# Kernel tuning notes

Measured on AMD Instinct MI355X. Metric: run time of the kernel, lower is better.

The kernel has to match this reference:

```python
import jax, jax.numpy as jnp
from jax import lax
import numpy as np

D_MODEL = 1024
BATCH = 2
SEQ = 8192
DEPTH = 1
DEC_BATCH = 8
DEC_SEQ = 32
PAST_LEN = 4096

CHUNK = 64
Q_BLOCK = 128
H_A = 8
NOPE = 64
ROPE = 32
DV = 64
Q_RANK = 384
KV_RANK = 256
ROPE_BASE = 10000.0
H_B = 8
D_HB = 64
D_FF = 2816
CONV_W = 3
EPS = 1e-6
NEG = -1e30
MLA_SCALE = (NOPE + ROPE) ** -0.5
SB_SCALE = D_HB ** -0.5
IN_SPLITS = [int(v) for v in np.cumsum([Q_RANK, KV_RANK, ROPE, H_B * D_HB, H_B * D_HB, H_B * D_HB, D_MODEL])]
N_IN = Q_RANK + KV_RANK + ROPE + 3 * H_B * D_HB + 2 * D_MODEL


def rms_norm(x, g):
    xf = x.astype(jnp.float32)
    y = xf * lax.rsqrt(jnp.mean(xf * xf, axis=-1, keepdims=True) + EPS)
    return (y * g.astype(jnp.float32)).astype(x.dtype)


def rope_tables(pos, dtype):
    inv = ROPE_BASE ** (-jnp.arange(0, ROPE, 2, dtype=jnp.float32) / ROPE)
    ang = pos.astype(jnp.float32)[:, None] * inv[None, :]
    return jnp.cos(ang).astype(dtype), jnp.sin(ang).astype(dtype)


def apply_rope(x, cos, sin):
    x1, x2 = x[..., :ROPE // 2], x[..., ROPE // 2:]
    return jnp.concatenate([x1 * cos - x2 * sin, x2 * cos + x1 * sin], axis=-1)


def mixer_inputs(h, pos, w_in, g_q_lat, w_uq, g_kv_lat):
    B, T, _ = h.shape
    p = h @ w_in
    q_lat, c_kv, k_r, q_b, k_b, v_b, g_a, g_b = jnp.split(p, IN_SPLITS, axis=-1)
    q = (rms_norm(q_lat, g_q_lat) @ w_uq).reshape(B, T, H_A, NOPE + ROPE)
    cos, sin = rope_tables(pos, h.dtype)
    q_nope = q[..., :NOPE]
    q_rope = apply_rope(q[..., NOPE:], cos[:, None, :], sin[:, None, :])
    k_rope = apply_rope(k_r, cos, sin)
    c_kv = rms_norm(c_kv, g_kv_lat)
    shp = (B, T, H_B, D_HB)
    return (q_nope, q_rope, c_kv, k_rope, q_b.reshape(shp), k_b.reshape(shp), v_b.reshape(shp),
            jax.nn.sigmoid(g_a), jax.nn.sigmoid(g_b))


def expand_latent(c_kv, w_uk, w_uv):
    B, S, _ = c_kv.shape
    return (c_kv @ w_uk).reshape(B, S, H_A, NOPE), (c_kv @ w_uv).reshape(B, S, H_A, DV)


def mla_attend(q_nope, q_rope, qpos, k_nope, k_rope, v, kpos):
    s = (jnp.einsum('bqhd,bshd->bhqs', q_nope, k_nope)
         + jnp.einsum('bqhr,bsr->bhqs', q_rope, k_rope)).astype(jnp.float32) * MLA_SCALE
    mask = (kpos[None, :] // CHUNK) <= (qpos[:, None] // CHUNK)
    p = jax.nn.softmax(jnp.where(mask, s, NEG), axis=-1)
    return jnp.einsum('bhqs,bshd->bqhd', p.astype(v.dtype), v)


def sb_attend(q, qpos, k, v, kpos):
    z = jnp.einsum('bqhd,bshd->bhqs', q, k).astype(jnp.float32) * SB_SCALE
    mask = kpos[None, :] < qpos[:, None]
    sp = jnp.where(mask, jax.nn.softplus(z), 0.0)
    later = lax.cumsum(sp, axis=3, reverse=True) - sp
    a = jnp.where(mask, jnp.exp(jax.nn.log_sigmoid(z) - later), 0.0)
    return jnp.einsum('bhqs,bshd->bqhd', a.astype(v.dtype), v)


def sweep_query_blocks(attend, qs, qpos, kvs, kpos):
    B, T = qs[0].shape[:2]
    nb = T // Q_BLOCK
    qs_b = tuple(jnp.moveaxis(q.reshape((B, nb, Q_BLOCK) + q.shape[2:]), 1, 0) for q in qs)
    qpos_b = qpos.reshape(nb, Q_BLOCK)

    def body(args):
        return attend(*args[:-1], args[-1], *kvs, kpos)

    out = lax.map(body, qs_b + (qpos_b,))
    return jnp.moveaxis(out, 0, 1).reshape((B, T) + out.shape[3:])


def conv_ffn(h, conv_state, w_up, conv_w, conv_b, w_down):
    T = h.shape[1]
    u = h @ w_up
    u_ext = jnp.concatenate([conv_state, u], axis=1)
    y = conv_b
    for i in range(CONV_W):
        y = y + conv_w[i] * u_ext[:, i:i + T]
    a, b = jnp.split(y, 2, axis=-1)
    return (jax.nn.gelu(a, approximate=True) * b) @ w_down, u_ext[:, T:]


def encoder_layer(x, c, pos, past, w_ada, b_ada, g_pre_mix, g_post_mix, g_pre_ffn, g_post_ffn,
                  w_in, g_q_lat, w_uq, g_kv_lat, w_uk, w_uv, w_proj_a, w_proj_b, w_out,
                  w_up, conv_w, conv_b, w_down):
    B, T, _ = x.shape
    ada = jax.nn.silu(c) @ w_ada + b_ada
    sh1, sc1, gt1, sh2, sc2, gt2 = [a[:, None, :] for a in jnp.split(ada, 6, axis=-1)]
    h = rms_norm(x, g_pre_mix) * (1 + sc1) + sh1
    q_nope, q_rope, c_kv, k_rope, q_b, k_b, v_b, g_a, g_b = mixer_inputs(h, pos, w_in, g_q_lat, w_uq, g_kv_lat)
    if past is None:
        k_nope, v_a = expand_latent(c_kv, w_uk, w_uv)
        o_a = sweep_query_blocks(mla_attend, (q_nope, q_rope), pos, (k_nope, k_rope, v_a), pos)
        o_b = sweep_query_blocks(sb_attend, (q_b,), pos, (k_b, v_b), pos)
        conv_state = jnp.zeros((B, CONV_W - 1, 2 * D_FF), x.dtype)
    else:
        past_ckv, past_krope, past_k, past_v, conv_state = past
        kpos = jnp.arange(past_ckv.shape[1] + T, dtype=jnp.int32)
        k_nope, v_a = expand_latent(jnp.concatenate([past_ckv, c_kv], axis=1), w_uk, w_uv)
        o_a = mla_attend(q_nope, q_rope, pos, k_nope, jnp.concatenate([past_krope, k_rope], axis=1), v_a, kpos)
        o_b = sb_attend(q_b, pos, jnp.concatenate([past_k, k_b], axis=1),
                        jnp.concatenate([past_v, v_b], axis=1), kpos)
    merged = (g_a * (o_a.reshape(B, T, H_A * DV) @ w_proj_a)
              + g_b * (o_b.reshape(B, T, H_B * D_HB) @ w_proj_b))
    x = x + gt1 * rms_norm(merged @ w_out, g_post_mix)
    h2 = rms_norm(x, g_pre_ffn) * (1 + sc2) + sh2
    f, new_conv = conv_ffn(h2, conv_state, w_up, conv_w, conv_b, w_down)
    x = x + gt2 * rms_norm(f, g_post_ffn)
    return x, (c_kv, k_rope, k_b, v_b, new_conv)


def setup_inputs(seed: int = 0) -> dict:
    key = jax.random.key(seed)
    ks = iter(jax.random.split(key, 40))
    nrm = lambda shape, s=1.0: jax.random.normal(next(ks), shape, jnp.float32) * s
    gain = lambda n: 1.0 + nrm((DEPTH, n), 0.05)
    L = DEPTH
    return {
        "x_prompt": nrm((BATCH, SEQ, D_MODEL)),
        "x_sample": nrm((DEC_BATCH, DEC_SEQ, D_MODEL)),
        "cache_mla_ckv": nrm((L, DEC_BATCH, PAST_LEN, KV_RANK)),
        "cache_mla_krope": nrm((L, DEC_BATCH, PAST_LEN, ROPE)),
        "cache_sb_k": nrm((L, DEC_BATCH, PAST_LEN, H_B, D_HB)),
        "cache_sb_v": nrm((L, DEC_BATCH, PAST_LEN, H_B, D_HB)),
        "state_ffn_conv": nrm((L, DEC_BATCH, CONV_W - 1, 2 * D_FF)),
        "c_prompt": nrm((BATCH, D_MODEL)),
        "c_sample": nrm((DEC_BATCH, D_MODEL)),
        "w_ada": nrm((L, D_MODEL, 6 * D_MODEL), D_MODEL ** -0.5),
        "b_ada": nrm((L, 6 * D_MODEL), 0.01),
        "g_pre_mix": gain(D_MODEL),
        "g_post_mix": gain(D_MODEL),
        "g_pre_ffn": gain(D_MODEL),
        "g_post_ffn": gain(D_MODEL),
        "w_in": nrm((L, D_MODEL, N_IN), D_MODEL ** -0.5),
        "g_q_lat": gain(Q_RANK),
        "w_uq": nrm((L, Q_RANK, H_A * (NOPE + ROPE)), Q_RANK ** -0.5),
        "g_kv_lat": gain(KV_RANK),
        "w_uk": nrm((L, KV_RANK, H_A * NOPE), KV_RANK ** -0.5),
        "w_uv": nrm((L, KV_RANK, H_A * DV), KV_RANK ** -0.5),
        "w_proj_a": nrm((L, H_A * DV, D_MODEL), (H_A * DV) ** -0.5),
        "w_proj_b": nrm((L, H_B * D_HB, D_MODEL), (H_B * D_HB) ** -0.5),
        "w_out": nrm((L, D_MODEL, D_MODEL), D_MODEL ** -0.5),
        "w_up": nrm((L, D_MODEL, 2 * D_FF), D_MODEL ** -0.5),
        "conv_w": nrm((L, CONV_W, 2 * D_FF), CONV_W ** -0.5),
        "conv_b": nrm((L, 2 * D_FF), 0.01),
        "w_down": nrm((L, D_FF, D_MODEL), D_FF ** -0.5),
    }


def reference(x_prompt, x_sample, cache_mla_ckv, cache_mla_krope, cache_sb_k, cache_sb_v, state_ffn_conv,
              c_prompt, c_sample, w_ada, b_ada, g_pre_mix, g_post_mix, g_pre_ffn, g_post_ffn,
              w_in, g_q_lat, w_uq, g_kv_lat, w_uk, w_uv, w_proj_a, w_proj_b, w_out,
              w_up, conv_w, conv_b, w_down):
    past_len = cache_mla_ckv.shape[2]
    pos_p = jnp.arange(x_prompt.shape[1], dtype=jnp.int32)
    pos_s = past_len + jnp.arange(x_sample.shape[1], dtype=jnp.int32)
    xp, xs = x_prompt, x_sample
    st_p = [[] for _ in range(5)]
    st_s = [[] for _ in range(5)]
    for l in range(DEPTH):
        w = (w_ada[l], b_ada[l], g_pre_mix[l], g_post_mix[l], g_pre_ffn[l], g_post_ffn[l],
             w_in[l], g_q_lat[l], w_uq[l], g_kv_lat[l], w_uk[l], w_uv[l], w_proj_a[l], w_proj_b[l], w_out[l],
             w_up[l], conv_w[l], conv_b[l], w_down[l])
        xp, sp = encoder_layer(xp, c_prompt, pos_p, None, *w)
        past = (cache_mla_ckv[l], cache_mla_krope[l], cache_sb_k[l], cache_sb_v[l], state_ffn_conv[l])
        xs, ss = encoder_layer(xs, c_sample, pos_s, past, *w)
        for i in range(5):
            st_p[i].append(sp[i])
            st_s[i].append(ss[i])
    p_ckv, p_kr, p_k, p_v, p_conv = [jnp.stack(a, axis=0) for a in st_p]
    s_ckv, s_kr, s_k, s_v, s_conv = [jnp.stack(a, axis=0) for a in st_s]
    return (xp, xs, p_ckv, p_kr, p_k, p_v, p_conv, s_ckv, s_kr, s_k, s_v, s_conv)
```

## Files before the change

kernel.hip:

```cpp
#include <hip/hip_runtime.h>
#include <hip/hip_cooperative_groups.h>
#include <stdint.h>
#include <stdio.h>
#include <string.h>
namespace cg = cooperative_groups;

typedef unsigned short bf16_t;
typedef short bf16x8 __attribute__((ext_vector_type(8)));
typedef short s16x4 __attribute__((ext_vector_type(4)));
typedef float f32x2 __attribute__((ext_vector_type(2)));
typedef float f32x4 __attribute__((ext_vector_type(4)));
typedef float f32x16 __attribute__((ext_vector_type(16)));
typedef unsigned u32x2 __attribute__((ext_vector_type(2)));
typedef unsigned u32x4 __attribute__((ext_vector_type(4)));
typedef __bf16 bf2_t __attribute__((ext_vector_type(2)));
#define DI __device__ __forceinline__

constexpr int DM = 1024, TP = 8192, MP = 16384, MS = 256, MT = 16640, PAST = 4096, SKEYS = 4128, SKP = 4160;
constexpr int KVROWS = MP + 8 * SKEYS;
constexpr int KVROWS_PAD = KVROWS + 64;
constexpr int DFF = 2816, DFF2 = 5632;
constexpr float EPS = 1e-6f;
constexpr float LOG2E = 1.4426950408889634f, LN2 = 0.6931471805599453f;
constexpr int NTHREADS = 512;
constexpr int LDS_BYTES = 131072 + 4096;
constexpr long O_Y = 0, O_CKV_P = 17039360, O_KR_P = 21233664, O_SBK_P = 21757952, O_SBV_P = 30146560, O_CONV_P = 38535168,
               O_CKV_S = 38557696, O_KR_S = 38623232, O_SBK_S = 38631424, O_SBV_S = 38762496, O_CONV_S = 38893568;

struct TJob { const float* src; const float* kscale; bf16_t* dst; int lds, coff, ldd, Klen, Nlen, zero, tile0, pad; };
constexpr int NTJ = 22;

struct Params {
    const float *x_p, *x_s, *c_ckv, *c_kr, *c_sbk, *c_sbv, *c_conv, *c_p, *c_s;
    const float *w_ada, *b_ada, *g_pre_mix, *g_post_mix, *g_pre_ffn, *g_post_ffn, *g_kv, *conv_w, *conv_b;
    float* out;
    bf16_t *WupT, *WdownT, *WinT, *WgT, *WuqT, *WukvT, *WpaT, *WpbT, *WoutT;
    float* ropeT; float* ada; unsigned* ctr; unsigned* bar;
    bf16_t *h, *o, *qlat, *latent, *krope, *kb, *vbT_p, *vbT_s, *qb, *q, *kva, *vaT_p, *vaT_s, *gates, *merged, *m2, *h2, *u, *g, *f;
    TJob tj[NTJ]; int ntj_tiles; int phase_lo, phase_hi, pad0;
};

#define LAS __attribute__((address_space(3)))
typedef const Params __attribute__((address_space(4))) * KP;
DI KP kparams() { KP p = (KP)__builtin_amdgcn_kernarg_segment_ptr(); asm volatile("" : "+s"(p)); return p; }
DI int otid() { int t = threadIdx.x; asm volatile("" : "+v"(t)); return t; }
DI int obid() { int b = blockIdx.x; asm volatile("" : "+s"(b)); return b; }
DI int ogrid() { int g = gridDim.x; asm volatile("" : "+s"(g)); return g; }
DI unsigned pk2(float a, float b) { f32x2 f = {a, b}; bf2_t r = __builtin_convertvector(f, bf2_t); return __builtin_bit_cast(unsigned, r); }
DI float bf_lo(unsigned u) { return __uint_as_float(u << 16); }
DI float bf_hi(unsigned u) { return __uint_as_float(u & 0xffff0000u); }
DI int kvrow_of(int row) { if (row < MP) return row; const int r = row - MP; return MP + (r >> 5) * SKEYS + PAST + (r & 31); }
DI int pos_of(int row) { return row < MP ? (row & (TP - 1)) : PAST + ((row - MP) & 31); }
DI int ada_b(int row) { return row < MP ? (row >> 13) : 2 + ((row - MP) >> 5); }
DI float sigmoidf_(float x) { return 1.0f / (1.0f + __expf(-x)); }

constexpr int BM = 256, BK = 64, HALF = 128, HT = HALF * BK;
DI int lds_byte(int r, int c) { int st = (r >> 4) * 2 + (c >> 5), rr = r & 15, cc = c & 31, ob = rr * 64 + cc * 2; return st * 1024 + (ob ^ (((ob >> 9) & 1) << 5)); }
DI void stage_rc(int b, int& R, int& C) { int st = b / 1024, sb = b % 1024, swz = sb ^ (((sb >> 9) & 1) << 5); R = (st >> 1) * 16 + swz / 64; C = (st & 1) * 32 + (swz % 64) / 2; }

enum { E_INPROJ = 0, E_GATE, E_UQ, E_UKV, E_PROJA, E_PROJB, E_PLAIN, E_UP };
struct GemmDesc { const bf16_t* A; const bf16_t* Bt; bf16_t* C; int lda, ldb, ldc, K, nM, nN, epi, start; };

DI void gemm_kloop(const char* cA, const char* cB, unsigned lda2, unsigned ldb2, int nt, LAS char* lds, f32x4 (&acc)[2][2][4][2]) {
    const int tid = otid(), wid = __builtin_amdgcn_readfirstlane(tid >> 6), lane = tid & 63, wr = wid >> 2, wc = wid & 3, fr = lane & 15, fq = lane >> 4;
    unsigned voffA[2], voffB[2];
#pragma unroll
    for (int i = 0; i < 2; ++i) { int R, C; stage_rc(tid * 16 + i * 8192, R, C); voffA[i] = (unsigned)R * lda2 + (unsigned)C * 2u; voffB[i] = (unsigned)R * ldb2 + (unsigned)C * 2u; }
    const size_t kstep = 128, hA = (size_t)HALF * lda2, hB = (size_t)HALF * ldb2;
    const unsigned ldsw = (unsigned)wid * 1024u;
    const int aoff = lds_byte(wr * 64 + fr, fq * 8), boff = lds_byte(wc * 32 + fr, fq * 8);
    constexpr int HTB = HT * 2;
#define SA(b, h) (((b) * 2 + (h)) * HTB)
#define SB(b, h) ((4 + (b) * 2 + (h)) * HTB)
#define STAGE(bufoff, gbase, voff) do { _Pragma("unroll") for (int _i = 0; _i < 2; ++_i) \
    __builtin_amdgcn_global_load_lds((const unsigned*)((const char*)(gbase) + (voff)[_i]), (LAS unsigned*)(lds + (bufoff) + ldsw + _i * 8192), 16, 0, 0); } while (0)
#define LDA(dst, b, h) do { _Pragma("unroll") for (int m = 0; m < 4; ++m) _Pragma("unroll") for (int k = 0; k < 2; ++k) dst[m][k] = *(const LAS bf16x8*)(lds + SA(b, h) + aoff + m * 2048 + k * 1024); } while (0)
#define LDB(dst, b, h) do { _Pragma("unroll") for (int n = 0; n < 2; ++n) _Pragma("unroll") for (int k = 0; k < 2; ++k) dst[n][k] = *(const LAS bf16x8*)(lds + SB(b, h) + boff + n * 2048 + k * 1024); } while (0)
#define MMA(ai, bj, At, Bt_) do { __builtin_amdgcn_s_setprio(1); _Pragma("unroll") for (int m = 0; m < 4; ++m) _Pragma("unroll") for (int n = 0; n < 2; ++n) _Pragma("unroll") for (int k = 0; k < 2; ++k) \
      acc[ai][bj][m][n] = __builtin_amdgcn_mfma_f32_16x16x32_bf16(Bt_[n][k], At[m][k], acc[ai][bj][m][n], 0, 0, 0); \
    __builtin_amdgcn_s_setprio(0); } while (0)
#define WAIT_V(n) asm volatile("s_waitcnt vmcnt(" #n ")" ::: "memory")
#define WAIT_L(n) asm volatile("s_waitcnt lgkmcnt(" #n ")" ::: "memory")
#define BAR __builtin_amdgcn_s_barrier()
#define SCHED __builtin_amdgcn_sched_barrier(0)
#pragma unroll
    for (int a = 0; a < 2; ++a)
#pragma unroll
        for (int b = 0; b < 2; ++b)
#pragma unroll
            for (int m = 0; m < 4; ++m)
#pragma unroll
                for (int n = 0; n < 2; ++n) acc[a][b][m][n] = (f32x4){0.f, 0.f, 0.f, 0.f};
    bf16x8 At[4][2], B0[2][2], B1[2][2];
    STAGE(SB(0, 0), cB, voffB); STAGE(SA(0, 0), cA, voffA); STAGE(SB(0, 1), cB + hB, voffB); STAGE(SA(0, 1), cA + hA, voffA);
    if (wr == 1) BAR;
    WAIT_V(4); BAR;
    STAGE(SB(1, 0), cB + kstep, voffB); STAGE(SA(1, 0), cA + kstep, voffA); STAGE(SB(1, 1), cB + hB + kstep, voffB);
    WAIT_V(6); BAR;
    for (int t = 0; t < nt - 2; t += 2) {
        const char* a1 = cA + (size_t)(t + 1) * kstep; const char* a2 = a1 + kstep; const char* a3 = a2 + kstep;
        const char* b2 = cB + (size_t)(t + 2) * kstep; const char* b3 = b2 + kstep;
        LDB(B0, 0, 0); SCHED; LDA(At, 0, 0); STAGE(SA(1, 1), a1 + hA, voffA);
        WAIT_L(8); BAR; WAIT_L(0); MMA(0, 0, At, B0); BAR; SCHED;
        LDB(B1, 0, 1); STAGE(SB(0, 0), b2, voffB);
        BAR; WAIT_L(0); MMA(0, 1, At, B1); BAR;
        LDA(At, 0, 1); STAGE(SA(0, 0), a2, voffA);
        BAR; WAIT_L(0); MMA(1, 0, At, B0); BAR; SCHED;
        STAGE(SB(0, 1), b2 + hB, voffB);
        WAIT_V(6); BAR; MMA(1, 1, At, B1); BAR;
        LDB(B0, 1, 0); SCHED; LDA(At, 1, 0); STAGE(SA(0, 1), a2 + hA, voffA);
        WAIT_L(8); BAR; WAIT_L(0); MMA(0, 0, At, B0); BAR; SCHED;
        LDB(B1, 1, 1); STAGE(SB(1, 0), b3, voffB);
        BAR; WAIT_L(0); MMA(0, 1, At, B1); BAR;
        LDA(At, 1, 1); STAGE(SA(1, 0), a3, voffA);
        BAR; WAIT_L(0); MMA(1, 0, At, B0); BAR; SCHED;
        STAGE(SB(1, 1), b3 + hB, voffB);
        WAIT_V(6); BAR; MMA(1, 1, At, B1); BAR;
    }
    { LDB(B0, 0, 0); LDA(At, 0, 0); STAGE(SA(1, 1), cA + (size_t)(nt - 1) * kstep + hA, voffA);
      BAR; WAIT_L(0); MMA(0, 0, At, B0); BAR;
      LDB(B1, 0, 1); BAR; WAIT_L(0); MMA(0, 1, At, B1); BAR;
      LDA(At, 0, 1); WAIT_V(4); BAR; WAIT_L(0); MMA(1, 0, At, B0); MMA(1, 1, At, B1); BAR; }
    { LDB(B0, 1, 0); LDA(At, 1, 0); WAIT_V(2); BAR; WAIT_L(0); MMA(0, 0, At, B0); BAR;
      LDB(B1, 1, 1); WAIT_V(0); BAR; WAIT_L(0); MMA(0, 1, At, B1); BAR;
      LDA(At, 1, 1); BAR; WAIT_L(0); MMA(1, 0, At, B0); MMA(1, 1, At, B1); BAR; }
    if (wr == 0) BAR;
}

#define EPI_ROWS for (int ai = 0; ai < 2; ++ai) for (int m = 0; m < 4; ++m, ({ asm volatile("" ::: "memory"); }))
#define EPI_COLS for (int bj = 0; bj < 2; ++bj) for (int n = 0; n < 2; ++n)

DI void store_bf4(bf16_t* p, f32x4 v) { u32x2 w; w.x = pk2(v[0], v[1]); w.y = pk2(v[2], v[3]); *(u32x2*)p = w; }

DI void gemm_run(const GemmDesc& d, char* lds) {
    float* xl = (float*)(lds + 131072);
    const int G = ogrid(), nun = d.nM * d.nN;
    const int wid = __builtin_amdgcn_readfirstlane(otid() >> 6), wr = wid >> 2, wc = wid & 3;
    for (int u = (int)((obid() + G - (d.start % G)) % G); u < nun; u += G) {
        const int pm = u / d.nN, pn = u % d.nN, brow = pm * BM, bcol = pn * BM;
        if (d.epi == E_UQ) {
            const int tq_ = otid(), r = tq_ >> 1, hf = tq_ & 1;
            const u32x4* src = (const u32x4*)(d.A + (long)(brow + r) * 384 + hf * 192);
            float s = 0.f;
#pragma unroll 4
            for (int i = 0; i < 24; ++i) { u32x4 v = src[i];
                for (int e = 0; e < 4; ++e) { float a = bf_lo(v[e]), b = bf_hi(v[e]); s += a * a + b * b; } }
            s += __shfl_xor(s, 1);
            if (hf == 0) xl[r] = rsqrtf(s * (1.0f / 384.0f) + EPS);
        }
        f32x4 acc[2][2][4][2];
        gemm_kloop((const char*)(d.A + (size_t)brow * d.lda), (const char*)(d.Bt + (size_t)bcol * d.ldb), (unsigned)d.lda * 2u, (unsigned)d.ldb * 2u, d.K / BK, (LAS char*)lds, acc);
        __syncthreads();
        int lane_e = threadIdx.x & 63; asm volatile("" : "+v"(lane_e));
        const int fr = lane_e & 15, fq = lane_e >> 4;
        KP P = kparams();
        const int rbase = brow + wr * 64 + fr, cbase = bcol + wc * 32 + fq * 4;
        switch (d.epi) {
        case E_INPROJ: {
            if (pn == 0) {
#pragma unroll
                EPI_ROWS { const int row = rbase + ai * 128 + m * 16;
#pragma unroll
                    EPI_COLS store_bf4(P->qlat + (long)row * 384 + (cbase + bj * 128 + n * 16), acc[ai][bj][m][n]); }
            } else if (pn == 1) {
#pragma unroll
                EPI_ROWS { const int row = rbase + ai * 128 + m * 16;
#pragma unroll
                    for (int n = 0; n < 2; ++n) store_bf4(P->qlat + (long)row * 384 + 256 + (wc * 32 + fq * 4 + n * 16), acc[ai][0][m][n]);
                    if (wc == 0) {
                        const int pos = pos_of(row);
                        const f32x4 cs0 = *(const f32x4*)(P->ropeT + (long)pos * 32 + fq * 8), cs1 = *(const f32x4*)(P->ropeT + (long)pos * 32 + fq * 8 + 4);
                        const f32x4 x1 = acc[ai][1][m][0], x2 = acc[ai][1][m][1];
                        f32x4 co = {cs0[0], cs0[2], cs1[0], cs1[2]}, si = {cs0[1], cs0[3], cs1[1], cs1[3]};
                        f32x4 o1 = x1 * co - x2 * si, o2 = x2 * co + x1 * si;
                        float* of = P->out + (row < MP ? O_KR_P + (long)row * 32 : O_KR_S + (long)(row - MP) * 32);
                        *(f32x4*)(of + fq * 4) = o1; *(f32x4*)(of + 16 + fq * 4) = o2;
                        bf16_t* ob = P->krope + (long)kvrow_of(row) * 32;
                        store_bf4(ob + fq * 4, o1); store_bf4(ob + 16 + fq * 4, o2);
                    } }
            } else if (pn == 2) {
                float ss[2][4];
#pragma unroll
                EPI_ROWS { float s = 0.f;
#pragma unroll
                    EPI_COLS { const f32x4 v = acc[ai][bj][m][n]; s += v[0] * v[0] + v[1] * v[1] + v[2] * v[2] + v[3] * v[3]; }
                    s += __shfl_xor(s, 16); s += __shfl_xor(s, 32); ss[ai][m] = s;
                    if (fq == 0) ((float*)lds)[(ai * 128 + wr * 64 + m * 16 + fr) * 4 + wc] = s; }
                __syncthreads();
#pragma unroll
                EPI_ROWS { const int rl = ai * 128 + wr * 64 + m * 16 + fr, row = brow + rl;
                    const f32x4 pp = *(const f32x4*)((float*)lds + rl * 4);
                    const float rstd = rsqrtf((pp[0] + pp[1] + pp[2] + pp[3]) * (1.0f / 256.0f) + EPS);
                    float* of = P->out + (row < MP ? O_CKV_P + (long)row * 256 : O_CKV_S + (long)(row - MP) * 256);
                    bf16_t* ob = P->latent + (long)kvrow_of(row) * 256;
#pragma unroll
                    EPI_COLS { const int c = wc * 32 + fq * 4 + bj * 128 + n * 16;
                        const f32x4 gv = *(const f32x4*)(P->g_kv + c); const f32x4 o = acc[ai][bj][m][n] * rstd * gv;
                        *(f32x4*)(of + c) = o; store_bf4(ob + c, o); } }
            } else if (pn <= 4) {
#pragma unroll
                EPI_ROWS { const int row = rbase + ai * 128 + m * 16;
#pragma unroll
                    EPI_COLS store_bf4(P->qb + (long)row * 512 + (cbase - 768 + bj * 128 + n * 16), acc[ai][bj][m][n] * 0.125f); }
            } else if (pn <= 6) {
#pragma unroll
                EPI_ROWS { const int row = rbase + ai * 128 + m * 16;
                    float* of = P->out + (row < MP ? O_SBK_P + (long)row * 512 : O_SBK_S + (long)(row - MP) * 512);
                    bf16_t* ob = P->kb + (long)kvrow_of(row) * 512;
#pragma unroll
                    EPI_COLS { const int c = cbase - 1280 + bj * 128 + n * 16; *(f32x4*)(of + c) = acc[ai][bj][m][n]; store_bf4(ob + c, acc[ai][bj][m][n]); } }
            } else {
#pragma unroll
                EPI_ROWS { const int row = rbase + ai * 128 + m * 16;
                    float* of = P->out + (row < MP ? O_SBV_P + (long)row * 512 : O_SBV_S + (long)(row - MP) * 512);
                    bf16_t* vt; int ldv;
                    if (row < MP) { vt = P->vbT_p + (long)(row >> 13) * 512 * TP + (row & (TP - 1)); ldv = TP; }
                    else { const int r = row - MP; vt = P->vbT_s + (long)(r >> 5) * 512 * SKP + PAST + (r & 31); ldv = SKP; }
#pragma unroll
                    EPI_COLS { const int c = cbase - 1792 + bj * 128 + n * 16; const f32x4 v = acc[ai][bj][m][n]; *(f32x4*)(of + c) = v;
                        const unsigned w0 = pk2(v[0], v[1]), w1 = pk2(v[2], v[3]);
                        vt[(long)(c + 0) * ldv] = (bf16_t)(w0 & 0xffff); vt[(long)(c + 1) * ldv] = (bf16_t)(w0 >> 16);
                        vt[(long)(c + 2) * ldv] = (bf16_t)(w1 & 0xffff); vt[(long)(c + 3) * ldv] = (bf16_t)(w1 >> 16); } }
            }
        } break;
        case E_GATE: {
#pragma unroll
            EPI_ROWS { const int row = rbase + ai * 128 + m * 16;
#pragma unroll
                EPI_COLS { const f32x4 v = acc[ai][bj][m][n]; f32x4 s = {sigmoidf_(v[0]), sigmoidf_(v[1]), sigmoidf_(v[2]), sigmoidf_(v[3])};
                    store_bf4(P->gates + (long)row * 2048 + (cbase + bj * 128 + n * 16), s); } }
        } break;
        case E_UQ: {
            const float qs = 0.10206207261596577f * LOG2E;
#pragma unroll
            EPI_ROWS { const int rl = ai * 128 + wr * 64 + m * 16 + fr, row = brow + rl; const float rs = xl[rl] * qs;
#pragma unroll
                for (int bj = 0; bj < 2; ++bj) { const int grp = pn * 8 + bj * 4 + wc; bf16_t* dst = P->q + (long)row * 768 + grp * 32 + fq * 4;
                    f32x4 v0 = acc[ai][bj][m][0] * rs, v1 = acc[ai][bj][m][1] * rs;
                    if (grp % 3 == 2) {
                        const int pos = pos_of(row);
                        const f32x4 cs0 = *(const f32x4*)(P->ropeT + (long)pos * 32 + fq * 8), cs1 = *(const f32x4*)(P->ropeT + (long)pos * 32 + fq * 8 + 4);
                        f32x4 co = {cs0[0], cs0[2], cs1[0], cs1[2]}, si = {cs0[1], cs0[3], cs1[1], cs1[3]};
                        const f32x4 o1 = v0 * co - v1 * si, o2 = v1 * co + v0 * si; v0 = o1; v1 = o2;
                    }
                    store_bf4(dst, v0); store_bf4(dst + 16, v1); } }
        } break;
        case E_UKV: {
#pragma unroll
            EPI_ROWS { const int row = rbase + ai * 128 + m * 16;
                if (pn < 2) {
#pragma unroll
                    EPI_COLS store_bf4(P->kva + (long)row * 512 + (cbase + bj * 128 + n * 16), acc[ai][bj][m][n]);
                } else {
                    bf16_t* vt; int ldv;
                    if (row < MP) { vt = P->vaT_p + (long)(row >> 13) * 512 * TP + (row & (TP - 1)); ldv = TP; }
                    else { const int r = row - MP, b = r / SKEYS; vt = P->vaT_s + (long)b * 512 * SKP + (r - b * SKEYS); ldv = SKP; }
                    if (row < KVROWS) {
#pragma unroll
                        EPI_COLS { const int c = cbase - 512 + bj * 128 + n * 16; const f32x4 v = acc[ai][bj][m][n];
                            const unsigned w0 = pk2(v[0], v[1]), w1 = pk2(v[2], v[3]);
                            vt[(long)(c + 0) * ldv] = (bf16_t)(w0 & 0xffff); vt[(long)(c + 1) * ldv] = (bf16_t)(w0 >> 16);
                            vt[(long)(c + 2) * ldv] = (bf16_t)(w1 & 0xffff); vt[(long)(c + 3) * ldv] = (bf16_t)(w1 >> 16); }
                    }
                } }
        } break;
        case E_PROJA: case E_PROJB: {
            const int goff = d.epi == E_PROJA ? 0 : 1024;
#pragma unroll
            EPI_ROWS { const int row = rbase + ai * 128 + m * 16;
#pragma unroll
                EPI_COLS { const int c = cbase + bj * 128 + n * 16; const u32x2 gw = *(const u32x2*)(P->gates + (long)row * 2048 + goff + c);
                    f32x4 gv = {bf_lo(gw.x), bf_hi(gw.x), bf_lo(gw.y), bf_hi(gw.y)}; f32x4 v = acc[ai][bj][m][n] * gv;
                    bf16_t* dst = P->merged + (long)row * 1024 + c;
                    if (d.epi == E_PROJB) { const u32x2 pw = *(const u32x2*)dst; f32x4 pv = {bf_lo(pw.x), bf_hi(pw.x), bf_lo(pw.y), bf_hi(pw.y)}; v += pv; }
                    store_bf4(dst, v); } }
        } break;
        case E_PLAIN: {
#pragma unroll
            EPI_ROWS { const int row = rbase + ai * 128 + m * 16;
#pragma unroll
                EPI_COLS store_bf4(d.C + (long)row * d.ldc + (cbase + bj * 128 + n * 16), acc[ai][bj][m][n]); }
        } break;
        case E_UP: {
#pragma unroll
            EPI_ROWS { const int row = rbase + ai * 128 + m * 16;
                float* cf = nullptr;
                if (row < MP) { const int t = row & (TP - 1); if (t >= TP - 2) cf = P->out + O_CONV_P + (long)((row >> 13) * 2 + (t - (TP - 2))) * DFF2; }
                else { const int r = row - MP, t = r & 31; if (t >= 30) cf = P->out + O_CONV_S + (long)((r >> 5) * 2 + (t - 30)) * DFF2; }
#pragma unroll
                EPI_COLS { const int c = cbase + bj * 128 + n * 16; store_bf4(P->u + (long)row * DFF2 + c, acc[ai][bj][m][n]);
                    if (cf) *(f32x4*)(cf + c) = acc[ai][bj][m][n]; } }
        } break;
        }
        __syncthreads();
    }
}

#define MFMA32(a, b, c) __builtin_amdgcn_mfma_f32_32x32x16_bf16((a), (b), (c), 0, 0, 0)
template <int KIND, int KSTEPS  >
DI void gemm_small(KP P, const bf16_t* A, int lda, const bf16_t* Bt, int ldb, int N, bf16_t* C, int ldc, char* lds) {
    const int tid = otid(), lane = tid & 63, w = tid >> 6, r = lane & 31, hh = lane >> 5, G = ogrid();
    const int ntask = 8 * (N >> 5);
    float* part = (float*)lds;
    for (int task = obid(); task < ntask; task += G) {
        const int rb = task & 7, cb = task >> 3, row0 = MP + rb * 32, col0 = cb * 32;
#pragma unroll
        for (int pass = 0; pass < (KIND == 2 ? 2 : 1); ++pass) {
            const bf16_t* ap = A + pass * 512 + (long)(row0 + r) * lda + w * (KSTEPS * 16) + 8 * hh;
            const bf16_t* bp = (pass ? P->WpbT : Bt) + (long)(col0 + r) * ldb + w * (KSTEPS * 16) + 8 * hh;
            f32x16 acc;
#pragma unroll
            for (int i = 0; i < 16; ++i) acc[i] = 0.f;
            constexpr int UN = KSTEPS > 11 ? 11 : KSTEPS;
#pragma unroll 1
            for (int s0 = 0; s0 < KSTEPS; s0 += UN) {
                bf16x8 af[UN], bf[UN];
#pragma unroll
                for (int s = 0; s < UN; ++s) { af[s] = *(const bf16x8*)(ap + (s0 + s) * 16); bf[s] = *(const bf16x8*)(bp + (s0 + s) * 16); }
#pragma unroll
                for (int s = 0; s < UN; ++s) acc = MFMA32(bf[s], af[s], acc);
            }
            float* pp = part + ((pass * 8 + w) * 32 + r) * 32 + 4 * hh;
#pragma unroll
            for (int g = 0; g < 4; ++g) *(f32x4*)(pp + 8 * g) = (f32x4){acc[4 * g], acc[4 * g + 1], acc[4 * g + 2], acc[4 * g + 3]};
        }
        __syncthreads();
        {
            const int e = tid * 2, rr = e >> 5, cc = e & 31;
            f32x2 s1 = {0.f, 0.f}, s2 = {0.f, 0.f};
#pragma unroll
            for (int ww = 0; ww < 8; ++ww) { s1 += *(const f32x2*)(part + (ww * 32 + rr) * 32 + cc); if (KIND == 2) s2 += *(const f32x2*)(part + ((8 + ww) * 32 + rr) * 32 + cc); }
            const long row = row0 + rr; const int col = col0 + cc;
            if (KIND == 1) { s1[0] = sigmoidf_(s1[0]); s1[1] = sigmoidf_(s1[1]); }
            if (KIND == 2) { const unsigned ga = *(const unsigned*)(P->gates + row * 2048 + col), gb = *(const unsigned*)(P->gates + row * 2048 + 1024 + col);
                s1[0] = s1[0] * bf_lo(ga) + s2[0] * bf_lo(gb); s1[1] = s1[1] * bf_hi(ga) + s2[1] * bf_hi(gb); }
            *(unsigned*)(C + row * ldc + col) = pk2(s1[0], s1[1]);
        }
        __syncthreads();
    }
}

DI int crow(int i, int h) { return (i & 3) + 8 * (i >> 2) + 4 * h; }

template <int MODE>
DI void attn_unit(KP P, char* lds, bool sample, int b, int h, int ublk) {
    constexpr int DQK = MODE == 0 ? 96 : 64, KS = DQK * 2 + 16, VS = 144, NS = DQK / 16;
    constexpr int KBYTES = 64 * KS, BUF = KBYTES + 64 * VS;
    const int tid = otid(), w = tid >> 6, lane = tid & 63, ql = lane & 31, hh = lane >> 5;
    const int kvrow0 = sample ? MP + b * SKEYS : b * TP;
    const int qrow0 = sample ? MP + b * 32 : b * TP + ublk * 256;
    const int ntiles = sample ? 65 : 4 * (ublk + 1);
    const int t0 = sample ? 0 : ublk * 256 + w * 32, tq = t0 + ql;
    int klim, wmax, wmin;
    if (MODE == 0) { if (sample) { klim = wmax = wmin = SKEYS; } else { klim = ((tq >> 6) + 1) << 6; wmax = (((t0 + 31) >> 6) + 1) << 6; wmin = ((t0 >> 6) + 1) << 6; } }
    else { if (sample) { klim = PAST + tq; wmax = PAST + 31; wmin = PAST; } else { klim = tq; wmax = t0 + 31; wmin = t0; } }
    const bool wactive = sample ? (w == 0) : true;
    const bf16_t* Kp; const bf16_t* Qp; const bf16_t* VT; int ldq; long ldv;
    if (MODE == 0) { Kp = P->kva + (long)kvrow0 * 512 + h * 64; Qp = P->q + (long)qrow0 * 768 + h * 96; ldq = 768;
        VT = sample ? P->vaT_s + (long)(b * 512 + h * 64) * SKP : P->vaT_p + (long)(b * 512 + h * 64) * TP; }
    else { Kp = P->kb + (long)kvrow0 * 512 + h * 64; Qp = P->qb + (long)qrow0 * 512 + h * 64; ldq = 512;
        VT = sample ? P->vbT_s + (long)(b * 512 + h * 64) * SKP : P->vbT_p + (long)(b * 512 + h * 64) * TP; }
    ldv = sample ? SKP : TP;
    const bf16_t* Kr = P->krope + (long)kvrow0 * 32;

    bf16x8 qf[NS];
    if (wactive) {
        const bf16_t* qp = Qp + (long)(w * 32 + ql) * ldq + 8 * hh;
#pragma unroll
        for (int s = 0; s < NS; ++s) qf[s] = *(const bf16x8*)(qp + 16 * s);
    } else {
#pragma unroll
        for (int s = 0; s < NS; ++s) qf[s] = (bf16x8){0, 0, 0, 0, 0, 0, 0, 0};
    }
    f32x16 O0, O1;
#pragma unroll
    for (int i = 0; i < 16; ++i) { O0[i] = 0.f; O1[i] = 0.f; }
    float mrun = -INFINITY, lrun = 0.f, carry = 0.f;
    bool wdone = !wactive;
    volatile int* flags = (volatile int*)(lds + 65536 + 64);

    u32x4 rk0, rk1, rv;
    const int krow_s = tid >> 3, kc_s = tid & 7, rrow_s = tid >> 2, rc_s = tid & 3;
    const bool f32path = (MODE == 1) && sample;
    const float* Kf = P->c_sbk + ((long)b * PAST * 512 + h * 64); const float* Vf = P->c_sbv + ((long)b * PAST * 512 + h * 64);
    auto load_tile = [&](int kt) {
        if (f32path && kt < 64) {
            const float* kp_ = Kf + (long)(kt * 64 + krow_s) * 512 + kc_s * 8; const float* vp_ = Vf + (long)(kt * 64 + krow_s) * 512 + kc_s * 8;
            const f32x4 a0 = *(const f32x4*)kp_, a1 = *(const f32x4*)(kp_ + 4), c0 = *(const f32x4*)vp_, c1 = *(const f32x4*)(vp_ + 4);
            rk0.x = pk2(a0[0], a0[1]); rk0.y = pk2(a0[2], a0[3]); rk0.z = pk2(a1[0], a1[1]); rk0.w = pk2(a1[2], a1[3]);
            rv.x = pk2(c0[0], c0[1]); rv.y = pk2(c0[2], c0[3]); rv.z = pk2(c1[0], c1[1]); rv.w = pk2(c1[2], c1[3]);
            return;
        }
        rk0 = *(const u32x4*)(Kp + (long)(kt * 64 + krow_s) * 512 + kc_s * 8);
        if (MODE == 0 && tid < 256) rk1 = *(const u32x4*)(Kr + (long)(kt * 64 + rrow_s) * 32 + rc_s * 8);
        rv = *(const u32x4*)(VT + (long)krow_s * ldv + kt * 64 + kc_s * 8);
    };
    auto store_tile = [&](int buf, int kt) {
        char* kb_ = lds + buf * BUF; char* vb_ = kb_ + KBYTES;
        *(u32x4*)(kb_ + krow_s * KS + kc_s * 16) = rk0;
        if (f32path && kt < 64) {
#pragma unroll
            for (int e = 0; e < 4; ++e) { *(bf16_t*)(vb_ + (kc_s * 8 + 2 * e) * VS + krow_s * 2) = (bf16_t)(rv[e] & 0xffff); *(bf16_t*)(vb_ + (kc_s * 8 + 2 * e + 1) * VS + krow_s * 2) = (bf16_t)(rv[e] >> 16); }
            return;
        }
        if (MODE == 0 && tid < 256) *(u32x4*)(kb_ + rrow_s * KS + 128 + rc_s * 16) = rk1;
        *(u32x4*)(vb_ + krow_s * VS + kc_s * 16) = rv;
    };
    load_tile(ntiles - 1); store_tile(0, ntiles - 1);
    __syncthreads();
    for (int it = 0; it < ntiles; ++it) {
        const int kt = ntiles - 1 - it, cur = it & 1;
        if (it + 1 < ntiles) load_tile(kt - 1);
        if (wactive && !wdone && kt * 64 < wmax) {
            const char* kb_ = lds + cur * BUF; const char* vb_ = kb_ + KBYTES;
            f32x16 S0, S1;
#pragma unroll
            for (int i = 0; i < 16; ++i) { S0[i] = 0.f; S1[i] = 0.f; }
#pragma unroll
            for (int s = 0; s < NS; ++s) {
                const bf16x8 k0 = *(const bf16x8*)(kb_ + ql * KS + (16 * s + 8 * hh) * 2);
                const bf16x8 k1 = *(const bf16x8*)(kb_ + (32 + ql) * KS + (16 * s + 8 * hh) * 2);
                S0 = MFMA32(k0, qf[s], S0); S1 = MFMA32(k1, qf[s], S1);
            }
            const bool need_mask = (kt * 64 + 64 > wmin);
            const int kbase = kt * 64 + 4 * hh;
            if (MODE == 0) {
                if (need_mask) {
#pragma unroll
                    for (int i = 0; i < 16; ++i) { const int key = kbase + (i & 3) + 8 * (i >> 2);
                        if (key >= klim) S0[i] = -INFINITY; if (key + 32 >= klim) S1[i] = -INFINITY; }
                }
                float mx = S0[0];
#pragma unroll
                for (int i = 1; i < 16; ++i) mx = fmaxf(mx, S0[i]);
#pragma unroll
                for (int i = 0; i < 16; ++i) mx = fmaxf(mx, S1[i]);
                mx = fmaxf(mx, __shfl_xor(mx, 32));
                const float mnew = fmaxf(mrun, mx);
                const float alpha = __builtin_amdgcn_exp2f(mrun - mnew);
                mrun = mnew;
                float ps = 0.f;
#pragma unroll
                for (int i = 0; i < 16; ++i) { S0[i] = __builtin_amdgcn_exp2f(S0[i] - mnew); S1[i] = __builtin_amdgcn_exp2f(S1[i] - mnew); ps += S0[i] + S1[i]; }
                lrun = lrun * alpha + ps;
#pragma unroll
                for (int i = 0; i < 16; ++i) { O0[i] *= alpha; O1[i] *= alpha; }
            } else {
                float gs[2][4], gp[2][4];
// ... 513 lines not shown
```

Before: 1.400 ms.

## Prefetch next GEMM tile during current tile's tail and epilogue

Inlines the k-loop into gemm_run and makes the tile loop persistent. The last k-iteration stages the first k-slices of the next output tile, so those global loads overlap the current epilogue instead of stalling at each tile start. The epilogue scratch (RMS partials, UQ row scales) moves to a separate LDS region past the staging buffers, which grows the LDS reservation, and block-wide syncthreads are replaced with lighter waitcnt+barrier pairs. This adds complexity in barrier pairing across tiles and some risk of LDS hazards.

```diff
diff --git a/kernel.hip b/kernel.hip
--- a/kernel.hip
+++ b/kernel.hip
@@ -23,7 +23,7 @@
 constexpr float EPS = 1e-6f;
 constexpr float LOG2E = 1.4426950408889634f, LN2 = 0.6931471805599453f;
 constexpr int NTHREADS = 512;
-constexpr int LDS_BYTES = 131072 + 4096;
+constexpr int LDS_BYTES = 131072 + 8192;
 constexpr long O_Y = 0, O_CKV_P = 17039360, O_KR_P = 21233664, O_SBK_P = 21757952, O_SBV_P = 30146560, O_CONV_P = 38535168,
                O_CKV_S = 38557696, O_KR_S = 38623232, O_SBK_S = 38631424, O_SBV_S = 38762496, O_CONV_S = 38893568;
 
@@ -61,21 +61,13 @@
 enum { E_INPROJ = 0, E_GATE, E_UQ, E_UKV, E_PROJA, E_PROJB, E_PLAIN, E_UP };
 struct GemmDesc { const bf16_t* A; const bf16_t* Bt; bf16_t* C; int lda, ldb, ldc, K, nM, nN, epi, start; };
 
-DI void gemm_kloop(const char* cA, const char* cB, unsigned lda2, unsigned ldb2, int nt, LAS char* lds, f32x4 (&acc)[2][2][4][2]) {
-    const int tid = otid(), wid = __builtin_amdgcn_readfirstlane(tid >> 6), lane = tid & 63, wr = wid >> 2, wc = wid & 3, fr = lane & 15, fq = lane >> 4;
-    unsigned voffA[2], voffB[2];
-#pragma unroll
-    for (int i = 0; i < 2; ++i) { int R, C; stage_rc(tid * 16 + i * 8192, R, C); voffA[i] = (unsigned)R * lda2 + (unsigned)C * 2u; voffB[i] = (unsigned)R * ldb2 + (unsigned)C * 2u; }
-    const size_t kstep = 128, hA = (size_t)HALF * lda2, hB = (size_t)HALF * ldb2;
-    const unsigned ldsw = (unsigned)wid * 1024u;
-    const int aoff = lds_byte(wr * 64 + fr, fq * 8), boff = lds_byte(wc * 32 + fr, fq * 8);
-    constexpr int HTB = HT * 2;
+constexpr int HTB = HT * 2;
 #define SA(b, h) (((b) * 2 + (h)) * HTB)
 #define SB(b, h) ((4 + (b) * 2 + (h)) * HTB)
 #define STAGE(bufoff, gbase, voff) do { _Pragma("unroll") for (int _i = 0; _i < 2; ++_i) \
-    __builtin_amdgcn_global_load_lds((const unsigned*)((const char*)(gbase) + (voff)[_i]), (LAS unsigned*)(lds + (bufoff) + ldsw + _i * 8192), 16, 0, 0); } while (0)
-#define LDA(dst, b, h) do { _Pragma("unroll") for (int m = 0; m < 4; ++m) _Pragma("unroll") for (int k = 0; k < 2; ++k) dst[m][k] = *(const LAS bf16x8*)(lds + SA(b, h) + aoff + m * 2048 + k * 1024); } while (0)
-#define LDB(dst, b, h) do { _Pragma("unroll") for (int n = 0; n < 2; ++n) _Pragma("unroll") for (int k = 0; k < 2; ++k) dst[n][k] = *(const LAS bf16x8*)(lds + SB(b, h) + boff + n * 2048 + k * 1024); } while (0)
+    __builtin_amdgcn_global_load_lds((const unsigned*)((const char*)(gbase) + (voff)[_i]), (LAS unsigned*)(ldsl + (bufoff) + ldsw + _i * 8192), 16, 0, 0); } while (0)
+#define LDA(dst, b, h) do { _Pragma("unroll") for (int m = 0; m < 4; ++m) _Pragma("unroll") for (int k = 0; k < 2; ++k) dst[m][k] = *(const LAS bf16x8*)(ldsl + SA(b, h) + aoff + m * 2048 + k * 1024); } while (0)
+#define LDB(dst, b, h) do { _Pragma("unroll") for (int n = 0; n < 2; ++n) _Pragma("unroll") for (int k = 0; k < 2; ++k) dst[n][k] = *(const LAS bf16x8*)(ldsl + SB(b, h) + boff + n * 2048 + k * 1024); } while (0)
 #define MMA(ai, bj, At, Bt_) do { __builtin_amdgcn_s_setprio(1); _Pragma("unroll") for (int m = 0; m < 4; ++m) _Pragma("unroll") for (int n = 0; n < 2; ++n) _Pragma("unroll") for (int k = 0; k < 2; ++k) \
       acc[ai][bj][m][n] = __builtin_amdgcn_mfma_f32_16x16x32_bf16(Bt_[n][k], At[m][k], acc[ai][bj][m][n], 0, 0, 0); \
     __builtin_amdgcn_s_setprio(0); } while (0)
@@ -83,74 +75,80 @@
 #define WAIT_L(n) asm volatile("s_waitcnt lgkmcnt(" #n ")" ::: "memory")
 #define BAR __builtin_amdgcn_s_barrier()
 #define SCHED __builtin_amdgcn_sched_barrier(0)
-#pragma unroll
-    for (int a = 0; a < 2; ++a)
-#pragma unroll
-        for (int b = 0; b < 2; ++b)
-#pragma unroll
-            for (int m = 0; m < 4; ++m)
-#pragma unroll
-                for (int n = 0; n < 2; ++n) acc[a][b][m][n] = (f32x4){0.f, 0.f, 0.f, 0.f};
+#define ZERO_ACC do { _Pragma("unroll") for (int a_ = 0; a_ < 2; ++a_) _Pragma("unroll") for (int b_ = 0; b_ < 2; ++b_) _Pragma("unroll") for (int m_ = 0; m_ < 4; ++m_) _Pragma("unroll") for (int n_ = 0; n_ < 2; ++n_) \
+    acc[a_][b_][m_][n_] = (f32x4){0.f, 0.f, 0.f, 0.f}; } while (0)
+
+#define EPI_ROWS for (int ai = 0; ai < 2; ++ai) for (int m = 0; m < 4; ++m, ({ asm volatile("" ::: "memory"); }))
+#define EPI_COLS for (int bj = 0; bj < 2; ++bj) for (int n = 0; n < 2; ++n)
+
+DI void store_bf4(bf16_t* p, f32x4 v) { u32x2 w; w.x = pk2(v[0], v[1]); w.y = pk2(v[2], v[3]); *(u32x2*)p = w; }
+
+DI void gemm_run(const GemmDesc& d, char* lds) {
+    LAS char* ldsl = (LAS char*)lds;
+    float* xl = (float*)(lds + 131072);
+    float* xp = (float*)(lds + 131072 + 4096);
+    const int G = ogrid(), nun = d.nM * d.nN, first = (int)((obid() + G - (d.start % G)) % G);
+    if (first >= nun) return;
+    const int tid = otid(), wid = __builtin_amdgcn_readfirstlane(tid >> 6), wr = wid >> 2, wc = wid & 3;
+    const unsigned lda2 = (unsigned)d.lda * 2u, ldb2 = (unsigned)d.ldb * 2u;
+    unsigned voffA[2], voffB[2];
+    { const int lane = tid & 63;
+#pragma unroll
+      for (int i = 0; i < 2; ++i) { int R, C; stage_rc(tid * 16 + i * 8192, R, C); voffA[i] = (unsigned)R * lda2 + (unsigned)C * 2u; voffB[i] = (unsigned)R * ldb2 + (unsigned)C * 2u; }
+      (void)lane; }
+    const size_t kstep = 128, hA = (size_t)HALF * lda2, hB = (size_t)HALF * ldb2;
+    const unsigned ldsw = (unsigned)wid * 1024u;
+    const int aoff = lds_byte(wr * 64 + (tid & 15), ((tid & 63) >> 4) * 8), boff = lds_byte(wc * 32 + (tid & 15), ((tid & 63) >> 4) * 8);
+    const int nt = d.K / BK;
+    int u = first;
+    const char* cA = (const char*)d.A + (size_t)(u / d.nN) * 2 * hA; const char* cB = (const char*)d.Bt + (size_t)(u % d.nN) * 2 * hB;
+    f32x4 acc[2][2][4][2];
+    ZERO_ACC;
     bf16x8 At[4][2], B0[2][2], B1[2][2];
     STAGE(SB(0, 0), cB, voffB); STAGE(SA(0, 0), cA, voffA); STAGE(SB(0, 1), cB + hB, voffB); STAGE(SA(0, 1), cA + hA, voffA);
     if (wr == 1) BAR;
     WAIT_V(4); BAR;
     STAGE(SB(1, 0), cB + kstep, voffB); STAGE(SA(1, 0), cA + kstep, voffA); STAGE(SB(1, 1), cB + hB + kstep, voffB);
     WAIT_V(6); BAR;
-    for (int t = 0; t < nt - 2; t += 2) {
-        const char* a1 = cA + (size_t)(t + 1) * kstep; const char* a2 = a1 + kstep; const char* a3 = a2 + kstep;
-        const char* b2 = cB + (size_t)(t + 2) * kstep; const char* b3 = b2 + kstep;
-        LDB(B0, 0, 0); SCHED; LDA(At, 0, 0); STAGE(SA(1, 1), a1 + hA, voffA);
-        WAIT_L(8); BAR; WAIT_L(0); MMA(0, 0, At, B0); BAR; SCHED;
-        LDB(B1, 0, 1); STAGE(SB(0, 0), b2, voffB);
-        BAR; WAIT_L(0); MMA(0, 1, At, B1); BAR;
-        LDA(At, 0, 1); STAGE(SA(0, 0), a2, voffA);
-        BAR; WAIT_L(0); MMA(1, 0, At, B0); BAR; SCHED;
-        STAGE(SB(0, 1), b2 + hB, voffB);
-        WAIT_V(6); BAR; MMA(1, 1, At, B1); BAR;
-        LDB(B0, 1, 0); SCHED; LDA(At, 1, 0); STAGE(SA(0, 1), a2 + hA, voffA);
-        WAIT_L(8); BAR; WAIT_L(0); MMA(0, 0, At, B0); BAR; SCHED;
-        LDB(B1, 1, 1); STAGE(SB(1, 0), b3, voffB);
-        BAR; WAIT_L(0); MMA(0, 1, At, B1); BAR;
-        LDA(At, 1, 1); STAGE(SA(1, 0), a3, voffA);
-        BAR; WAIT_L(0); MMA(1, 0, At, B0); BAR; SCHED;
-        STAGE(SB(1, 1), b3 + hB, voffB);
-        WAIT_V(6); BAR; MMA(1, 1, At, B1); BAR;
-    }
-    { LDB(B0, 0, 0); LDA(At, 0, 0); STAGE(SA(1, 1), cA + (size_t)(nt - 1) * kstep + hA, voffA);
-      BAR; WAIT_L(0); MMA(0, 0, At, B0); BAR;
-      LDB(B1, 0, 1); BAR; WAIT_L(0); MMA(0, 1, At, B1); BAR;
-      LDA(At, 0, 1); WAIT_V(4); BAR; WAIT_L(0); MMA(1, 0, At, B0); MMA(1, 1, At, B1); BAR; }
-    { LDB(B0, 1, 0); LDA(At, 1, 0); WAIT_V(2); BAR; WAIT_L(0); MMA(0, 0, At, B0); BAR;
-      LDB(B1, 1, 1); WAIT_V(0); BAR; WAIT_L(0); MMA(0, 1, At, B1); BAR;
-      LDA(At, 1, 1); BAR; WAIT_L(0); MMA(1, 0, At, B0); MMA(1, 1, At, B1); BAR; }
-    if (wr == 0) BAR;
-}
-
-#define EPI_ROWS for (int ai = 0; ai < 2; ++ai) for (int m = 0; m < 4; ++m, ({ asm volatile("" ::: "memory"); }))
-#define EPI_COLS for (int bj = 0; bj < 2; ++bj) for (int n = 0; n < 2; ++n)
-
-DI void store_bf4(bf16_t* p, f32x4 v) { u32x2 w; w.x = pk2(v[0], v[1]); w.y = pk2(v[2], v[3]); *(u32x2*)p = w; }
-
-DI void gemm_run(const GemmDesc& d, char* lds) {
-    float* xl = (float*)(lds + 131072);
-    const int G = ogrid(), nun = d.nM * d.nN;
-    const int wid = __builtin_amdgcn_readfirstlane(otid() >> 6), wr = wid >> 2, wc = wid & 3;
-    for (int u = (int)((obid() + G - (d.start % G)) % G); u < nun; u += G) {
+    for (;;) {
+        const int un = u + G; const bool has_next = un < nun;
+        const char* nA = has_next ? (const char*)d.A + (size_t)(un / d.nN) * 2 * hA : cA; const char* nB = has_next ? (const char*)d.Bt + (size_t)(un % d.nN) * 2 * hB : cB;
+        for (int t = 0; t < nt; t += 2) {
+            const bool last = (t == nt - 2);
+            const char* a1 = cA + (size_t)(t + 1) * kstep;
+            const char* a2 = last ? nA : cA + (size_t)(t + 2) * kstep; const char* b2 = last ? nB : cB + (size_t)(t + 2) * kstep;
+            const char* a3 = a2 + kstep; const char* b3 = b2 + kstep;
+            LDB(B0, 0, 0); SCHED; LDA(At, 0, 0); STAGE(SA(1, 1), a1 + hA, voffA);
+            WAIT_L(8); BAR; WAIT_L(0); MMA(0, 0, At, B0); BAR; SCHED;
+            LDB(B1, 0, 1); STAGE(SB(0, 0), b2, voffB);
+            BAR; WAIT_L(0); MMA(0, 1, At, B1); BAR;
+            LDA(At, 0, 1); STAGE(SA(0, 0), a2, voffA);
+            BAR; WAIT_L(0); MMA(1, 0, At, B0); BAR; SCHED;
+            STAGE(SB(0, 1), b2 + hB, voffB);
+            WAIT_V(6); BAR; MMA(1, 1, At, B1); BAR;
+            LDB(B0, 1, 0); SCHED; LDA(At, 1, 0); STAGE(SA(0, 1), a2 + hA, voffA);
+            WAIT_L(8); BAR; WAIT_L(0); MMA(0, 0, At, B0); BAR; SCHED;
+            LDB(B1, 1, 1); STAGE(SB(1, 0), b3, voffB);
+            BAR; WAIT_L(0); MMA(0, 1, At, B1); BAR;
+            LDA(At, 1, 1); STAGE(SA(1, 0), a3, voffA);
+            BAR; WAIT_L(0); MMA(1, 0, At, B0); BAR; SCHED;
+            STAGE(SB(1, 1), b3 + hB, voffB);
+            WAIT_V(6); BAR; MMA(1, 1, At, B1); BAR;
+        }
+        if (wr == 0) BAR;
+        {
         const int pm = u / d.nN, pn = u % d.nN, brow = pm * BM, bcol = pn * BM;
         if (d.epi == E_UQ) {
             const int tq_ = otid(), r = tq_ >> 1, hf = tq_ & 1;
             const u32x4* src = (const u32x4*)(d.A + (long)(brow + r) * 384 + hf * 192);
-            float s = 0.f;
+            float sq = 0.f;
 #pragma unroll 4
             for (int i = 0; i < 24; ++i) { u32x4 v = src[i];
-                for (int e = 0; e < 4; ++e) { float a = bf_lo(v[e]), b = bf_hi(v[e]); s += a * a + b * b; } }
-            s += __shfl_xor(s, 1);
-            if (hf == 0) xl[r] = rsqrtf(s * (1.0f / 384.0f) + EPS);
-        }
-        f32x4 acc[2][2][4][2];
-        gemm_kloop((const char*)(d.A + (size_t)brow * d.lda), (const char*)(d.Bt + (size_t)bcol * d.ldb), (unsigned)d.lda * 2u, (unsigned)d.ldb * 2u, d.K / BK, (LAS char*)lds, acc);
-        __syncthreads();
+                for (int e = 0; e < 4; ++e) { float a_ = bf_lo(v[e]), b_ = bf_hi(v[e]); sq += a_ * a_ + b_ * b_; } }
+            sq += __shfl_xor(sq, 1);
+            if (hf == 0) xl[r] = rsqrtf(sq * (1.0f / 384.0f) + EPS);
+            WAIT_L(0); BAR; asm volatile("" ::: "memory");
+        }
         int lane_e = threadIdx.x & 63; asm volatile("" : "+v"(lane_e));
         const int fr = lane_e & 15, fq = lane_e >> 4;
         KP P = kparams();
@@ -185,11 +183,11 @@
 #pragma unroll
                     EPI_COLS { const f32x4 v = acc[ai][bj][m][n]; s += v[0] * v[0] + v[1] * v[1] + v[2] * v[2] + v[3] * v[3]; }
                     s += __shfl_xor(s, 16); s += __shfl_xor(s, 32); ss[ai][m] = s;
-                    if (fq == 0) ((float*)lds)[(ai * 128 + wr * 64 + m * 16 + fr) * 4 + wc] = s; }
-                __syncthreads();
+                    if (fq == 0) xp[(ai * 128 + wr * 64 + m * 16 + fr) * 4 + wc] = s; }
+                WAIT_L(0); BAR; asm volatile("" ::: "memory");
 #pragma unroll
                 EPI_ROWS { const int rl = ai * 128 + wr * 64 + m * 16 + fr, row = brow + rl;
-                    const f32x4 pp = *(const f32x4*)((float*)lds + rl * 4);
+                    const f32x4 pp = *(const f32x4*)(xp + rl * 4);
                     const float rstd = rsqrtf((pp[0] + pp[1] + pp[2] + pp[3]) * (1.0f / 256.0f) + EPS);
                     float* of = P->out + (row < MP ? O_CKV_P + (long)row * 256 : O_CKV_S + (long)(row - MP) * 256);
                     bf16_t* ob = P->latent + (long)kvrow_of(row) * 256;
@@ -292,8 +290,14 @@
                     if (cf) *(f32x4*)(cf + c) = acc[ai][bj][m][n]; } }
         } break;
         }
-        __syncthreads();
-    }
+        }
+        if (!has_next) break;
+        ZERO_ACC;
+        u = un; cA = nA; cB = nB;
+        if (wr == 1) BAR;
+    }
+    WAIT_V(0);
+    BAR;
 }
 
 #define MFMA32(a, b, c) __builtin_amdgcn_mfma_f32_32x32x16_bf16((a), (b), (c), 0, 0, 0)
```

New measurement: 1.370 ms. -2.2%, faster.
